# Performance work log

Hardware: AMD Instinct MI355X
Metric: run time of the kernel (lower is better)

Reference implementation:

```python
import jax, jax.numpy as jnp
from jax import lax

D_MODEL = 1024
BATCH = 16
SEQ = 4096
DEPTH = 1
DEC_BATCH = 128
DEC_SEQ = 1
PAST_LEN = 8192

HEAD_DIM = 64
HEADS_PER_GROUP = 4
DIL_GROUPS = ((128, 1), (512, 4), (2048, 16))
N_HEADS_A = HEADS_PER_GROUP * len(DIL_GROUPS)
D_ATTN = N_HEADS_A * HEAD_DIM
D_GMLP = 512
GMLP_GROUPS = 4
GMLP_GROUP_DIM = D_GMLP // GMLP_GROUPS
CHUNK = 128
D_FF = 2816
N_ADA = 9
EPS = 1e-6
IN_SPLITS = (D_ATTN, 2 * D_ATTN, 3 * D_ATTN, 3 * D_ATTN + D_GMLP, 3 * D_ATTN + 2 * D_GMLP,
             3 * D_ATTN + 2 * D_GMLP + D_MODEL)
D_IN = 3 * D_ATTN + 2 * D_GMLP + 2 * D_MODEL


def rms_norm(x, g):
    xf = x.astype(jnp.float32)
    r = lax.rsqrt(jnp.mean(xf * xf, axis=-1, keepdims=True) + EPS)
    return (xf * r).astype(x.dtype) * g


def layer_norm(x, g, b):
    xf = x.astype(jnp.float32)
    mu = jnp.mean(xf, axis=-1, keepdims=True)
    var = jnp.mean(jnp.square(xf - mu), axis=-1, keepdims=True)
    return ((xf - mu) * lax.rsqrt(var + EPS)).astype(x.dtype) * g + b


def swiglu(h, w_up, w_down):
    a, b = jnp.split(h @ w_up, 2, axis=-1)
    return (jax.nn.silu(a) * b) @ w_down


def dilated_attn_prompt(q, k, v, window, dil):
    B, S, H, dh = q.shape
    nk = window // dil
    span = nk * dil
    s_pad = -(-S // span) * span
    nb = s_pad // span

    def to_blocks(t):
        t = jnp.pad(t, ((0, 0), (0, s_pad - S), (0, 0), (0, 0)))
        return t.reshape(B, nb, nk, dil, H, dh).transpose(0, 3, 4, 1, 2, 5)

    def with_prev(t):
        prev = jnp.pad(t, ((0, 0), (0, 0), (0, 0), (1, 0), (0, 0), (0, 0)))[:, :, :, :-1]
        return jnp.concatenate([prev, t], axis=4)

    qb = to_blocks(q)
    k2 = with_prev(to_blocks(k))
    v2 = with_prev(to_blocks(v))
    s = jnp.einsum("brhnid,brhnjd->brhnij", qb, k2,
                   preferred_element_type=jnp.float32) * (dh ** -0.5)
    i = jnp.arange(nk)[:, None]
    j = jnp.arange(2 * nk)[None, :]
    band = (j >= i) & (j <= i + nk)
    not_before_start = (jnp.arange(nb) > 0)[:, None, None] | (j >= nk)[None]
    mask = band[None] & not_before_start
    s = jnp.where(mask, s, -jnp.inf)
    lse = jax.nn.logsumexp(s, axis=-1)
    p = jnp.exp(s - lse[..., None]).astype(v.dtype)
    o = jnp.einsum("brhnij,brhnjd->brhnid", p, v2)
    o = o.transpose(0, 3, 4, 1, 2, 5).reshape(B, s_pad, H, dh)[:, :S]
    lse = lse.transpose(0, 3, 4, 1, 2).reshape(B, s_pad, H)[:, :S]
    return o, lse


def dilated_attn_sample(q, k_all, v_all, window, dil):
    Bd, T, H, dh = q.shape
    L = k_all.shape[1] - T
    nk = window // dil
    idx = (L + jnp.arange(T))[:, None] - dil * jnp.arange(nk + 1)[None, :]
    valid = idx >= 0
    idx = jnp.maximum(idx, 0)
    kg = k_all[:, idx]
    vg = v_all[:, idx]
    s = jnp.einsum("bthd,btkhd->bthk", q, kg,
                   preferred_element_type=jnp.float32) * (dh ** -0.5)
    s = jnp.where(valid[None, :, None, :], s, -jnp.inf)
    lse = jax.nn.logsumexp(s, axis=-1)
    p = jnp.exp(s - lse[..., None]).astype(v_all.dtype)
    o = jnp.einsum("bthk,btkhd->bthd", p, vg)
    return o, lse


def token_mix(h, caches, w_in, w_ba, w_bb, w_o, v_ln_g, v_ln_b, w_s, b_s):
    B, T, _ = h.shape
    proj = h @ w_in
    q, k, v, u, vb, ga, gb = jnp.split(proj, IN_SPLITS, axis=-1)
    shp = (B, T, N_HEADS_A, HEAD_DIM)
    q, k, v = q.reshape(shp), k.reshape(shp), v.reshape(shp)

    outs, lses, kv_states = [], [], []
    for g, (win, dil) in enumerate(DIL_GROUPS):
        sl = slice(g * HEADS_PER_GROUP, (g + 1) * HEADS_PER_GROUP)
        kv_new = jnp.stack([k[:, :, sl], v[:, :, sl]], axis=2)
        if caches is None:
            kv_all = kv_new
            o, lse = dilated_attn_prompt(q[:, :, sl], k[:, :, sl], v[:, :, sl], win, dil)
        else:
            kv_all = jnp.concatenate([caches[g], kv_new], axis=1)
            o, lse = dilated_attn_sample(q[:, :, sl], kv_all[:, :, 0], kv_all[:, :, 1], win, dil)
        kv_states.append(kv_all[:, kv_all.shape[1] - min(win, kv_all.shape[1]):])
        outs.append(o)
        lses.append(lse)
    wts = jax.nn.softmax(jnp.stack(lses, axis=0), axis=0)
    attn = (jnp.stack(outs, axis=0) * wts[..., None].astype(h.dtype))
    attn = attn.transpose(1, 2, 0, 3, 4).reshape(B, T, D_ATTN)

    vn = layer_norm(vb, v_ln_g, v_ln_b)
    ws = w_s * jnp.tril(jnp.ones((CHUNK, CHUNK), w_s.dtype))
    if caches is None:
        vc = vn.reshape(B, T // CHUNK, CHUNK, GMLP_GROUPS, GMLP_GROUP_DIM)
        mixed = jnp.einsum("gij,bcjgd->bcigd", ws, vc) + b_s.T[None, None, :, :, None]
        v_state = vn[:, T - CHUNK:]
    else:
        vc = vn.reshape(B, T, GMLP_GROUPS, GMLP_GROUP_DIM)
        mixed = jnp.einsum("gij,bjgd->bigd", ws[:, :T, :T], vc) + b_s[:, :T].T[None, :, :, None]
        v_state = vn
    gm = u * mixed.reshape(B, T, D_GMLP)

    merged = jax.nn.sigmoid(ga) * (attn @ w_ba) + jax.nn.sigmoid(gb) * (gm @ w_bb)
    return merged @ w_o, (kv_states[0], kv_states[1], kv_states[2], v_state)


def decoder_layer(x, c, caches, ada_w, ada_b, norm_g, ffn1_up, ffn1_down, w_in, w_ba, w_bb, w_o,
                  v_ln_g, v_ln_b, w_s, b_s, ffn2_up, ffn2_down):
    B = c.shape[0]
    mod = (jax.nn.silu(c) @ ada_w + ada_b).reshape(B, N_ADA, D_MODEL)[:, None]

    def pre(i, t):
        return rms_norm(t, norm_g[i]) * (1 + mod[:, :, 3 * i + 1]) + mod[:, :, 3 * i]

    x = x + 0.5 * mod[:, :, 2] * swiglu(pre(0, x), ffn1_up, ffn1_down)
    y, states = token_mix(pre(1, x), caches, w_in, w_ba, w_bb, w_o, v_ln_g, v_ln_b, w_s, b_s)
    x = x + mod[:, :, 5] * y
    x = x + 0.5 * mod[:, :, 8] * swiglu(pre(2, x), ffn2_up, ffn2_down)
    return x, states


def setup_inputs(seed: int = 0) -> dict:
    key = jax.random.key(seed)
    ks = jax.random.split(key, 24)
    f32 = jnp.float32

    def nrm(k, shape, scale):
        return jax.random.normal(k, shape, f32) * scale

    lens = [min(w, PAST_LEN) for w, _ in DIL_GROUPS]
    return {
        "x_prompt": nrm(ks[0], (BATCH, SEQ, D_MODEL), 1.0),
        "x_sample": nrm(ks[1], (DEC_BATCH, DEC_SEQ, D_MODEL), 1.0),
        "c_prompt": nrm(ks[2], (BATCH, D_MODEL), 1.0),
        "c_sample": nrm(ks[3], (DEC_BATCH, D_MODEL), 1.0),
        "cache_kv_g0": nrm(ks[4], (DEPTH, DEC_BATCH, lens[0], 2, HEADS_PER_GROUP, HEAD_DIM), 1.0),
        "cache_kv_g1": nrm(ks[5], (DEPTH, DEC_BATCH, lens[1], 2, HEADS_PER_GROUP, HEAD_DIM), 1.0),
        "cache_kv_g2": nrm(ks[6], (DEPTH, DEC_BATCH, lens[2], 2, HEADS_PER_GROUP, HEAD_DIM), 1.0),
        "ada_w": nrm(ks[7], (DEPTH, D_MODEL, N_ADA * D_MODEL), 0.5 * D_MODEL ** -0.5),
        "ada_b": nrm(ks[8], (DEPTH, N_ADA * D_MODEL), 0.02),
        "norm_g": 1.0 + nrm(ks[9], (DEPTH, 3, D_MODEL), 0.02),
        "ffn1_up": nrm(ks[10], (DEPTH, D_MODEL, 2 * D_FF), D_MODEL ** -0.5),
        "ffn1_down": nrm(ks[11], (DEPTH, D_FF, D_MODEL), D_FF ** -0.5),
        "w_in": nrm(ks[12], (DEPTH, D_MODEL, D_IN), D_MODEL ** -0.5),
        "w_branch_a": nrm(ks[13], (DEPTH, D_ATTN, D_MODEL), D_ATTN ** -0.5),
        "w_branch_b": nrm(ks[14], (DEPTH, D_GMLP, D_MODEL), D_GMLP ** -0.5),
        "w_out": nrm(ks[15], (DEPTH, D_MODEL, D_MODEL), D_MODEL ** -0.5),
        "v_ln_g": 1.0 + nrm(ks[16], (DEPTH, D_GMLP), 0.02),
        "v_ln_b": nrm(ks[17], (DEPTH, D_GMLP), 0.02),
        "w_spatial": nrm(ks[18], (DEPTH, GMLP_GROUPS, CHUNK, CHUNK), CHUNK ** -0.5),
        "b_spatial": 1.0 + nrm(ks[19], (DEPTH, GMLP_GROUPS, CHUNK), 0.02),
        "ffn2_up": nrm(ks[20], (DEPTH, D_MODEL, 2 * D_FF), D_MODEL ** -0.5),
        "ffn2_down": nrm(ks[21], (DEPTH, D_FF, D_MODEL), D_FF ** -0.5),
        "final_g": 1.0 + nrm(ks[22], (D_MODEL,), 0.02),
    }


def reference(x_prompt, x_sample, c_prompt, c_sample, cache_kv_g0, cache_kv_g1, cache_kv_g2,
              ada_w, ada_b, norm_g, ffn1_up, ffn1_down, w_in, w_branch_a, w_branch_b, w_out,
              v_ln_g, v_ln_b, w_spatial, b_spatial, ffn2_up, ffn2_down, final_g):
    hp, hs = x_prompt, x_sample
    st_p, st_s = [], []
    for l in range(DEPTH):
        weights = (ada_w[l], ada_b[l], norm_g[l], ffn1_up[l], ffn1_down[l], w_in[l], w_branch_a[l],
                   w_branch_b[l], w_out[l], v_ln_g[l], v_ln_b[l], w_spatial[l], b_spatial[l],
                   ffn2_up[l], ffn2_down[l])
        hp, sp = decoder_layer(hp, c_prompt, None, *weights)
        hs, ss = decoder_layer(hs, c_sample, (cache_kv_g0[l], cache_kv_g1[l], cache_kv_g2[l]), *weights)
        st_p.append(sp)
        st_s.append(ss)
    y_prompt = rms_norm(hp, final_g)
    y_sample = rms_norm(hs, final_g)
    kv_g0_prompt = jnp.stack([s[0] for s in st_p])
    kv_g1_prompt = jnp.stack([s[1] for s in st_p])
    kv_g2_prompt = jnp.stack([s[2] for s in st_p])
    vrows_prompt = jnp.stack([s[3] for s in st_p])
    kv_g0_sample = jnp.stack([s[0] for s in st_s])
    kv_g1_sample = jnp.stack([s[1] for s in st_s])
    kv_g2_sample = jnp.stack([s[2] for s in st_s])
    vrows_sample = jnp.stack([s[3] for s in st_s])
    return (y_prompt, y_sample, kv_g0_prompt, kv_g1_prompt, kv_g2_prompt, vrows_prompt,
            kv_g0_sample, kv_g1_sample, kv_g2_sample, vrows_sample)
```

## Files before the change

### kernel.hip

```cpp
#include <hip/hip_runtime.h>
#include <cstdio>
#include <cstdint>

#define LAS __attribute__((address_space(3)))
#define GAS __attribute__((address_space(1)))
typedef unsigned short bf16_t;
typedef short bf16x8 __attribute__((ext_vector_type(8)));
typedef short s16x4 __attribute__((ext_vector_type(4)));
typedef float f32x4 __attribute__((ext_vector_type(4)));
typedef float f32x2 __attribute__((ext_vector_type(2)));
typedef float f32x16 __attribute__((ext_vector_type(16)));
typedef unsigned u32x4 __attribute__((ext_vector_type(4)));
typedef unsigned u32x2 __attribute__((ext_vector_type(2)));
typedef GAS unsigned gu32;

#ifndef SIMPLE_GEMM
#define SIMPLE_GEMM 0
#endif

constexpr int D = 1024, NB = 16, SEQ = 4096, MP = NB * SEQ  , DB = 128  , MPAD = MP + 256;
constexpr int FF = 2816, DIN = 5376, DATT = 768, DG = 512, KAG = DATT + DG  , NADA = 9 * D;
constexpr int NMOD = NB + DB;
constexpr float EPS = 1e-6f;
constexpr size_t O_YP = 0, O_YS = 67108864, O_KV0P = 67239936, O_KV1P = 68288512, O_KV2P = 72482816, O_VRP = 89260032,
// ... 409 lines not shown

#define RLX_AGENT __ATOMIC_RELAXED, __HIP_MEMORY_SCOPE_AGENT
#define LDS_WAIT() asm volatile("s_waitcnt lgkmcnt(0)" ::: "memory")
#define VM_WAIT() asm volatile("s_waitcnt vmcnt(0)" ::: "memory")

#define XB_TMO      128
#define XB_XCNT(j)  (256  + 64 * (j))
#define XB_XSUB(j)  (1280 + 64 * (j))
#define XB_XGEN(j)  (2304 + 64 * (j))
#define XB_TOP      3328
#define XB_TOPGEN   3392
#define XCD_BAR_WORDS 3456
#define XB_SPIN_CAP (1u << 18)

__device__ __forceinline__ unsigned xb_ld(unsigned* p)              { return __hip_atomic_load(p, __ATOMIC_RELAXED, __HIP_MEMORY_SCOPE_AGENT); }
__device__ __forceinline__ unsigned xb_add(unsigned* p, unsigned v) { return __hip_atomic_fetch_add(p, v, __ATOMIC_RELAXED, __HIP_MEMORY_SCOPE_AGENT); }
__device__ __forceinline__ unsigned xb_xcc_id() { return (unsigned)__builtin_amdgcn_s_getreg((3 << 11) | 20) & 0xFu; }
#define XB_SPIN(cond, bar) do { unsigned _sp = 0; while (cond) { __builtin_amdgcn_s_sleep(1); \
    if ((++_sp & 255u) == 0u) { if (xb_ld(&(bar)[XB_TMO])) break; if (_sp > XB_SPIN_CAP) { atomicAdd(&(bar)[XB_TMO], 1u); break; } } } } while (0)

struct XcdBarrier {
    unsigned* bar; unsigned x;
    volatile LAS unsigned* st;
};

__device__ __forceinline__ XcdBarrier xcd_barrier_post(unsigned* bar, volatile LAS unsigned* st) {
    XcdBarrier b; b.bar = bar; b.x = xb_xcc_id(); b.st = st;
    if (threadIdx.x == 0) (void)xb_add(&bar[XB_XCNT(b.x)], 1u);
    return b;
}
__device__ __forceinline__ void xcd_barrier_complete(unsigned* bar, unsigned x, unsigned& nloc, unsigned& nx) {
    const unsigned G = gridDim.x * gridDim.y * gridDim.z;
    unsigned sum, cnt, mine, sp = 0u;
    for (;;) {
        sum = 0u; cnt = 0u; mine = 0u;
#pragma unroll
        for (unsigned j = 0; j < 16; ++j) { const unsigned c = xb_ld(&bar[XB_XCNT(j)]); sum += c; cnt += (c > 0u) ? 1u : 0u; mine = (j == x) ? c : mine; }
        if (sum == G) break;
        __builtin_amdgcn_s_sleep(1);
        if ((++sp & 255u) == 0u) { if (xb_ld(&bar[XB_TMO])) break; if (sp > XB_SPIN_CAP) { atomicAdd(&bar[XB_TMO], 1u); break; } }
    }
    nloc = mine > 0u ? mine : 1u; nx = cnt > 0u ? cnt : 1u;
}

__device__ __forceinline__ void xcd_barrier(const XcdBarrier& b) {
    asm volatile("s_waitcnt vmcnt(0)" ::: "memory");
    __syncthreads();
    if (threadIdx.x == 0) {
        unsigned* bar = b.bar;
        __builtin_amdgcn_s_waitcnt(0);
        unsigned nloc = b.st[0], nx = b.st[1];
        if (nloc == 0u) { xcd_barrier_complete(bar, b.x, nloc, nx); b.st[0] = nloc; b.st[1] = nx; }
        const unsigned old = xb_add(&bar[XB_XSUB(b.x)], 1u);
        const unsigned gen = old / nloc;
        if (old + 1u == (gen + 1u) * nloc) {
            __builtin_amdgcn_fence(__ATOMIC_RELEASE, "agent");
            asm volatile("s_waitcnt vmcnt(0)" ::: "memory");
            const unsigned og = xb_add(&bar[XB_TOP], 1u);
            const unsigned tg = og / nx;
            if (og + 1u == (tg + 1u) * nx) xb_add(&bar[XB_TOPGEN], 1u);
            else XB_SPIN(xb_ld(&bar[XB_TOPGEN]) == tg, bar);
            __builtin_amdgcn_fence(__ATOMIC_ACQUIRE, "agent");
            xb_add(&bar[XB_XGEN(b.x)], 1u);
            asm volatile("s_waitcnt vmcnt(0)" ::: "memory");
        } else {
            XB_SPIN(xb_ld(&bar[XB_XGEN(b.x)]) == gen, bar);
            __builtin_amdgcn_fence(__ATOMIC_ACQUIRE, "agent");
            asm volatile("s_waitcnt vmcnt(0)" ::: "memory");
        }
    }
    __syncthreads();
}

__device__ __forceinline__ float wave_sum(float v) {
#pragma unroll
    for (int o = 1; o < 64; o <<= 1) v += __shfl_xor(v, o);
    return v;
}
__device__ __forceinline__ float wave_max(float v) {
#pragma unroll
    for (int o = 1; o < 64; o <<= 1) v = fmaxf(v, __shfl_xor(v, o));
    return v;
}
__device__ __forceinline__ unsigned offb(unsigned row, unsigned ch) { return 256u * row + 16u * (ch ^ (((row & 3u) << 2) | ((row >> 2) & 3u))); }
typedef short v4i16_t __attribute__((ext_vector_type(4)));
__device__ __forceinline__ s16x4 tr_read(LAS unsigned char* p) { return __builtin_bit_cast(s16x4, __builtin_amdgcn_ds_read_tr16_b64_v4i16((LAS v4i16_t*)p)); }
__device__ __forceinline__ int crow(int reg, int h) { return (reg & 3) + 8 * (reg >> 2) + 4 * h; }
#define MFMA32(a, b, c) __builtin_amdgcn_mfma_f32_32x32x16_bf16((a), (b), (c), 0, 0, 0)
#define MFMA16(a, b, c) __builtin_amdgcn_mfma_f32_16x16x32_bf16((a), (b), (c), 0, 0, 0)

struct Args { const float* in[23]; float* out; unsigned char* ws; int ph_lo, ph_hi, li, pad; };

__device__ __forceinline__ void p0_transpose_item(const float* W, int K, int N, bf16_t* WT, int ldt, int koff, int mode, LAS float* scr, int item, int lane) {
    const int nblk = N / 32, kb = item / nblk, nb = item % nblk, k0 = 64 * kb, n0 = 32 * nb;
#pragma unroll 8
    for (int i = 0; i < 32; ++i) { const int kk = 2 * i + (lane >> 5); scr[kk * 33 + (lane & 31)] = W[(size_t)(k0 + kk) * N + n0 + (lane & 31)]; }
    LDS_WAIT(); asm volatile("" ::: "memory");
    int rbase = n0;
    if (mode == 1) { const int j = n0 >= FF ? n0 - FF : n0; rbase = 256 * (j >> 7) + (j & 127) + (n0 >= FF ? 128 : 0); }
    const int c = lane & 7;
#pragma unroll
    for (int j = 0; j < 4; ++j) { const int n = (lane >> 3) + 8 * j; const LAS float* s = scr + (8 * c) * 33 + n;
        u32x4 o; o.x = cvt_pk_bf16(s[0 * 33], s[1 * 33]); o.y = cvt_pk_bf16(s[2 * 33], s[3 * 33]); o.z = cvt_pk_bf16(s[4 * 33], s[5 * 33]); o.w = cvt_pk_bf16(s[6 * 33], s[7 * 33]);
        *(u32x4*)(WT + (size_t)(rbase + n) * ldt + koff + k0 + 8 * c) = o; }
    LDS_WAIT(); asm volatile("" ::: "memory");
}
struct KvCopy {
    const float *c0, *c1, *c2; float* out;
    static constexpr int NJ = 4, HR0 = DB * 128 * 2, HR1 = DB * 512 * 2, HR2 = DB * 2048 * 2, WC0 = HR0 / NJ, WC1 = HR1 / NJ, WC2 = HR2 / NJ, WCT = WC0 + WC1 + WC2;
    __device__ __forceinline__ unsigned locate(int wck, int lane, const char*& src, char*& dst) const {
        const float* c; size_t ob; int L;
        if (wck < WC0) { c = c0; ob = O_KV0S; L = 128; } else if (wck < WC0 + WC1) { wck -= WC0; c = c1; ob = O_KV1S; L = 512; } else { wck -= WC0 + WC1; c = c2; ob = O_KV2S; L = 2048; }
        const size_t off = (size_t)wck * (NJ * 1024) + lane * 16 + 2048;
        src = (const char*)c + 2048 + off; dst = (char*)(out + ob) + off;
        unsigned mask = 0u;
#pragma unroll
        for (int j = 0; j < NJ; ++j) { const int hr = wck * NJ + j; if (wck < WC2 && (((hr >> 1) & (L - 1)) != L - 1)) mask |= 1u << j; }
        return mask;
    }
    __device__ __forceinline__ void run(int first, int j0, int j1, int wave, int lane) const {
        for (int j = j0; j < j1; j += 2) {
            const char *sa, *sb; char *da, *db;
            const int wa = first + wave + 8 * j, wb = wa + 8; const bool hb = j + 1 < j1;
            const unsigned ma = __builtin_amdgcn_readfirstlane(locate(wa, lane, sa, da)), mb = hb ? __builtin_amdgcn_readfirstlane(locate(wb, lane, sb, db)) : 0u;
            f32x4 va[NJ], vb[NJ];
#pragma unroll
            for (int q = 0; q < NJ; ++q) { if (ma & (1u << q)) va[q] = __builtin_nontemporal_load((const f32x4*)(sa + (q * 1024 - 2048))); if (mb & (1u << q)) vb[q] = __builtin_nontemporal_load((const f32x4*)(sb + (q * 1024 - 2048))); }
#pragma unroll
            for (int q = 0; q < NJ; ++q) { if (ma & (1u << q)) __builtin_nontemporal_store(va[q], (f32x4*)(da + (q * 1024 - 2048))); if (mb & (1u << q)) __builtin_nontemporal_store(vb[q], (f32x4*)(db + (q * 1024 - 2048))); }
        }
    }
};
constexpr int KV_PER_PHASE = KvCopy::WCT / 4, KV_PER_CU = KV_PER_PHASE / 256, KV_PER_WAVE = KV_PER_CU / 8;
static_assert(KV_PER_PHASE * 4 == KvCopy::WCT && KV_PER_CU * 256 == KV_PER_PHASE && KV_PER_WAVE * 8 == KV_PER_CU, "KV copy split");
template <int NBF>
__device__ __forceinline__ void skinny_dot(f32x4 (&acc)[NBF], const bf16_t* ap, const bf16_t* bp0, const bf16_t* bp1, int nsteps) {
    for (int s = 0; s < nsteps; s += 8) {
        bf16x8 a[8], b0[8], b1[8];
#pragma unroll
        for (int j = 0; j < 8; ++j) { a[j] = *(const bf16x8*)(ap + (s + j) * 32); b0[j] = *(const bf16x8*)(bp0 + (s + j) * 32); if (NBF > 1) b1[j] = *(const bf16x8*)(bp1 + (s + j) * 32); }
#pragma unroll
        for (int j = 0; j < 8; ++j) { acc[0] = MFMA16(b0[j], a[j], acc[0]); if (NBF > 1) acc[1] = MFMA16(b1[j], a[j], acc[1]); }
    }
}

__device__ __forceinline__ void norm_mod_rows(const float* X, const float* XSmp, const float* gain, const float* mod, int idx, bf16_t* XN, int gw, int NGW, int lane) {
    for (int blk = gw; blk < MP / 32 + DB; blk += NGW) {
        const bool smp = blk >= MP / 32;
        const int b = smp ? NB + (blk - MP / 32) : (blk >> 7);
        const float* mp = mod + (size_t)b * NADA + (3 * idx) * D;
        f32x4 ca[4], cs[4];
#pragma unroll
        for (int j = 0; j < 4; ++j) { const int col = 4 * lane + 256 * j; const f32x4 gg = *(const f32x4*)(gain + col), sc = *(const f32x4*)(mp + D + col); ca[j] = gg * (sc + 1.0f); cs[j] = *(const f32x4*)(mp + col); }
        const int nrows = smp ? 1 : 32;
        const float* src = smp ? XSmp + (size_t)(blk - MP / 32) * D : X + (size_t)blk * 32 * D;
        bf16_t* dst = XN + (smp ? (size_t)(MP + blk - MP / 32) : (size_t)blk * 32) * D;
        for (int rr = 0; rr < nrows; ++rr) {
            f32x4 v[4]; float ss = 0.f;
#pragma unroll
            for (int j = 0; j < 4; ++j) { v[j] = *(const f32x4*)(src + (size_t)rr * D + 4 * lane + 256 * j); ss += (v[j][0] * v[j][0] + v[j][1] * v[j][1]) + (v[j][2] * v[j][2] + v[j][3] * v[j][3]); }
            const float r = __builtin_amdgcn_rsqf(wave_sum(ss) * (1.0f / D) + EPS);
#pragma unroll
            for (int j = 0; j < 4; ++j) { const f32x4 o = v[j] * r * ca[j] + cs[j]; u32x2 w; w.x = cvt_pk_bf16(o[0], o[1]); w.y = cvt_pk_bf16(o[2], o[3]); *(u32x2*)(dst + (size_t)rr * D + 4 * lane + 256 * j) = w; }
        }
    }
}
__device__ __forceinline__ void final_norm_rows(float* Y, const float* XSmp, float* YS, const float* gain, int gw, int NGW, int lane) {
    f32x4 cg[4];
#pragma unroll
    for (int j = 0; j < 4; ++j) cg[j] = *(const f32x4*)(gain + 4 * lane + 256 * j);
    for (int blk = gw; blk < MP / 32 + DB; blk += NGW) {
        const bool smp = blk >= MP / 32;
        const int nrows = smp ? 1 : 32;
        const float* src = smp ? XSmp + (size_t)(blk - MP / 32) * D : Y + (size_t)blk * 32 * D;
        float* dst = smp ? YS + (size_t)(blk - MP / 32) * D : Y + (size_t)blk * 32 * D;
        for (int rr = 0; rr < nrows; ++rr) {
            f32x4 v[4]; float ss = 0.f;
#pragma unroll
            for (int j = 0; j < 4; ++j) { v[j] = *(const f32x4*)(src + (size_t)rr * D + 4 * lane + 256 * j); ss += (v[j][0] * v[j][0] + v[j][1] * v[j][1]) + (v[j][2] * v[j][2] + v[j][3] * v[j][3]); }
            const float r = __builtin_amdgcn_rsqf(wave_sum(ss) * (1.0f / D) + EPS);
#pragma unroll
            for (int j = 0; j < 4; ++j) *(f32x4*)(dst + (size_t)rr * D + 4 * lane + 256 * j) = v[j] * r * cg[j];
        }
    }
}

struct AttnUnit { int hp, g, b, dsh, r, n, head0; size_t tok0; };
__device__ __forceinline__ AttnUnit attn_decode(int unit) {
    AttnUnit a; a.hp = unit & 1; const int rn = (unit >> 1) & 31, gb = unit >> 6; a.g = gb % 3; a.b = gb / 3;
    a.dsh = 2 * a.g; const int dil = 1 << a.dsh; a.r = rn & (dil - 1); a.n = rn >> a.dsh; a.tok0 = (size_t)a.b * SEQ + a.r; a.head0 = 4 * a.g + 2 * a.hp; return a;
}
__device__ __forceinline__ void attn_load(const bf16_t* QKV, int unit, int tid, u32x4 (&kreg)[8], u32x4 (&vreg)[8]) {
    const AttnUnit a = attn_decode(unit);
    const int jj_lo = (a.n == 0) ? 128 : 0;
#pragma unroll
    for (int it = 0; it < 8; ++it) {
        const int cid = it * 512 + tid, row = cid >> 4, ch = cid & 15;
        if (row >= jj_lo) {
            const size_t tok = a.tok0 + ((size_t)((a.n - 1) * 128 + row) << a.dsh);
            const bf16_t* src = QKV + tok * 2304 + a.head0 * 64 + ch * 8;
            kreg[it] = *(const u32x4*)(src + DATT); vreg[it] = *(const u32x4*)(src + 2 * DATT);
        }
    }
}
__device__ __forceinline__ void attn_load_q(const bf16_t* QKV, int unit, int wave, int lane, bf16x8 (&qf)[4]) {
    const AttnUnit a = attn_decode(unit);
    const int hsel = wave >> 2, qsub = wave & 3, ql = lane & 31, h = lane >> 5;
    const size_t tokq = a.tok0 + ((size_t)(a.n * 128 + 32 * qsub + ql) << a.dsh);
    const bf16_t* qp = QKV + tokq * 2304 + (a.head0 + hsel) * 64 + 8 * h;
#pragma unroll
    for (int dc = 0; dc < 4; ++dc) qf[dc] = *(const bf16x8*)(qp + 16 * dc);
}
__device__ __forceinline__ void attn_write(LAS unsigned char* lds, int unit, int tid, const u32x4 (&kreg)[8], const u32x4 (&vreg)[8]) {
    const AttnUnit a = attn_decode(unit);
    const int jj_lo = (a.n == 0) ? 128 : 0;
    LAS unsigned char* Kimg = lds; LAS unsigned char* Vimg = lds + 65536;
#pragma unroll
    for (int it = 0; it < 8; ++it) {
        const int cid = it * 512 + tid, row = cid >> 4, ch = cid & 15;
        if (row >= jj_lo) { *(LAS u32x4*)(Kimg + offb(row, ch)) = kreg[it]; *(LAS u32x4*)(Vimg + offb(row, ch)) = vreg[it]; }
    }
}
__device__ __forceinline__ void attn_compute(LAS unsigned char* lds, bf16_t* AG, float* LSE, int unit, int wave, int lane, const bf16x8 (&qf)[4]) {
    const AttnUnit a = attn_decode(unit);
    const int n = a.n;
    LAS unsigned char* Kimg = lds; LAS unsigned char* Vimg = lds + 65536;
    const int hsel = wave >> 2, qsub = wave & 3, ql = lane & 31, h = lane >> 5;
    const int q4 = (lane & 15) >> 2, p4 = lane & 3, blk = (lane >> 4) & 1;
    const size_t tokq = a.tok0 + ((size_t)(n * 128 + 32 * qsub + ql) << a.dsh);
    const float cs = 0.125f * 1.44269504089f;
    f32x16 o0, o1;
#pragma unroll
    for (int i = 0; i < 16; ++i) { o0[i] = 0.f; o1[i] = 0.f; }
    float m = -INFINITY, l = 0.f;
#pragma unroll
    for (int tt = 0; tt < 5; ++tt) {
        const int jt = qsub + tt;
        if (!(n == 0 && jt < 4)) {
            f32x16 s;
#pragma unroll
            for (int i = 0; i < 16; ++i) s[i] = 0.f;
#pragma unroll
            for (int dc = 0; dc < 4; ++dc) { const bf16x8 kf = *(const LAS bf16x8*)(Kimg + offb(32 * jt + ql, hsel * 8 + 2 * dc + h)); s = MFMA32(kf, qf[dc], s); }
            float tm = -INFINITY;
#pragma unroll
            for (int i = 0; i < 16; ++i) { const int kr = crow(i, h); bool ok = true; if (tt == 0) ok = (kr >= ql); if (tt == 4) ok = (kr <= ql); s[i] = ok ? s[i] : -INFINITY; tm = fmaxf(tm, s[i]); }
            tm = fmaxf(tm, __shfl_xor(tm, 32));
            const float mn = fmaxf(m, tm), alpha = __builtin_amdgcn_exp2f((m - mn) * cs), mc = mn * cs;
            m = mn;
            float ps = 0.f;
#pragma unroll
            for (int i = 0; i < 16; ++i) { const float p = __builtin_amdgcn_exp2f(s[i] * cs - mc); s[i] = p; ps += p; }
            l = l * alpha + ps;
#pragma unroll
            for (int i = 0; i < 16; ++i) { o0[i] *= alpha; o1[i] *= alpha; }
#pragma unroll
            for (int ks = 0; ks < 2; ++ks) {
                u32x4 pw;
                pw.x = cvt_pk_bf16(s[8 * ks + 0], s[8 * ks + 1]); pw.y = cvt_pk_bf16(s[8 * ks + 2], s[8 * ks + 3]);
                pw.z = cvt_pk_bf16(s[8 * ks + 4], s[8 * ks + 5]); pw.w = cvt_pk_bf16(s[8 * ks + 6], s[8 * ks + 7]);
                const bf16x8 pf = __builtin_bit_cast(bf16x8, pw);
                const int row0 = 32 * jt + 16 * ks + 4 * h + q4;
#pragma unroll
                for (int c = 0; c < 2; ++c) {
                    const int chv = hsel * 8 + 4 * c + 2 * blk + (p4 >> 1);
                    const s16x4 lo = tr_read(Vimg + offb(row0, chv) + 8 * (p4 & 1)), hi = tr_read(Vimg + offb(row0 + 8, chv) + 8 * (p4 & 1));
                    const bf16x8 vf = __builtin_shufflevector(lo, hi, 0, 1, 2, 3, 4, 5, 6, 7);
                    if (c == 0) o0 = MFMA32(vf, pf, o0); else o1 = MFMA32(vf, pf, o1);
                }
            }
        }
    }
    l += __shfl_xor(l, 32);
    const float inv = 1.0f / l;
    bf16_t* op = AG + tokq * KAG + (a.head0 + hsel) * 64 + 4 * h;
#pragma unroll
    for (int gq = 0; gq < 4; ++gq) {
        u32x2 w0, w1;
        w0.x = cvt_pk_bf16(o0[4 * gq] * inv, o0[4 * gq + 1] * inv); w0.y = cvt_pk_bf16(o0[4 * gq + 2] * inv, o0[4 * gq + 3] * inv);
        w1.x = cvt_pk_bf16(o1[4 * gq] * inv, o1[4 * gq + 1] * inv); w1.y = cvt_pk_bf16(o1[4 * gq + 2] * inv, o1[4 * gq + 3] * inv);
        *(u32x2*)(op + 8 * gq) = w0; *(u32x2*)(op + 32 + 8 * gq) = w1;
    }
    if (h == 0) LSE[tokq * 12 + a.head0 + hsel] = m * 0.125f + __logf(l);
}
__device__ __forceinline__ void attn_prompt_phase(LAS unsigned char* lds, const bf16_t* QKV, bf16_t* AG, float* LSE, int vcu, int G, int tid, int wave, int lane) {
    constexpr int NU = NB * 3 * 32 * 2;
    u32x4 kreg[8], vreg[8]; bf16x8 qn[4], qc[4];
    int u = vcu;
    if (u < NU) { attn_load(QKV, u, tid, kreg, vreg); attn_load_q(QKV, u, wave, lane, qn); }
    while (u < NU) {
        attn_write(lds, u, tid, kreg, vreg);
#pragma unroll
        for (int dc = 0; dc < 4; ++dc) qc[dc] = qn[dc];
        __syncthreads();
        const int un = u + G;
        if (un < NU) { attn_load(QKV, un, tid, kreg, vreg); attn_load_q(QKV, un, wave, lane, qn); }
        attn_compute(lds, AG, LSE, u, wave, lane, qc);
        __syncthreads();
        u = un;
    }
}

__device__ __forceinline__ void gmlp_phase(LAS unsigned char* lds, const bf16_t* VB, const bf16_t* U, const bf16_t* WSP, const float* bsp, const float* lng, const float* lnb, bf16_t* AG, float* out,
                                           int vcu, int G, int wave, int lane) {
    const int grp = wave >> 1, ql = lane & 31, h = lane >> 5, q4 = (lane & 15) >> 2, p4 = lane & 3, blk = (lane >> 4) & 1;
    bf16x8 bw[20];
    {
        const bf16_t* wg = WSP + (size_t)grp * 128 * 128 + 8 * h;
        int idx = 0;
#pragma unroll
        for (int s = 0; s < 8; ++s)
#pragma unroll
            for (int it = s >> 1; it < 4; ++it) { bw[idx] = *(const bf16x8*)(wg + (size_t)(32 * it + ql) * 128 + 16 * s); ++idx; }
    }
    const f32x4 g0 = *(const f32x4*)(lng + 8 * lane), g1 = *(const f32x4*)(lng + 8 * lane + 4), b0 = *(const f32x4*)(lnb + 8 * lane), b1 = *(const f32x4*)(lnb + 8 * lane + 4);
    for (int unit = vcu; unit < NB * 32; unit += G) {
        const int b = unit >> 5, c = unit & 31;
        const size_t tokb = (size_t)b * SEQ + c * 128;
        {
            LAS unsigned char* img = lds + (lane >> 4) * 32768;
            u32x4 xr[16];
#pragma unroll
            for (int jr = 0; jr < 16; ++jr) xr[jr] = *(const u32x4*)(VB + (tokb + 16 * wave + jr) * DG + 8 * lane);
#pragma unroll
            for (int jr = 0; jr < 16; ++jr) {
                const int j = 16 * wave + jr; const u32x4 x = xr[jr];
                f32x4 v0, v1; v0[0] = bflo(x.x); v0[1] = bfhi(x.x); v0[2] = bflo(x.y); v0[3] = bfhi(x.y); v1[0] = bflo(x.z); v1[1] = bfhi(x.z); v1[2] = bflo(x.w); v1[3] = bfhi(x.w);
                const float mean = wave_sum((v0[0] + v0[1]) + (v0[2] + v0[3]) + (v1[0] + v1[1]) + (v1[2] + v1[3])) * (1.0f / DG);
                v0 = v0 - mean; v1 = v1 - mean;
                const float var = wave_sum((v0[0] * v0[0] + v0[1] * v0[1]) + (v0[2] * v0[2] + v0[3] * v0[3]) + (v1[0] * v1[0] + v1[1] * v1[1]) + (v1[2] * v1[2] + v1[3] * v1[3])) * (1.0f / DG);
                const float rstd = __builtin_amdgcn_rsqf(var + EPS);
                v0 = v0 * rstd * g0 + b0; v1 = v1 * rstd * g1 + b1;
                if (c == 31) { float* vo = out + O_VRP + ((size_t)b * 128 + j) * DG + 8 * lane; *(f32x4*)vo = v0; *(f32x4*)(vo + 4) = v1; }
                u32x4 w; w.x = cvt_pk_bf16(v0[0], v0[1]); w.y = cvt_pk_bf16(v0[2], v0[3]); w.z = cvt_pk_bf16(v1[0], v1[1]); w.w = cvt_pk_bf16(v1[2], v1[3]);
                *(LAS u32x4*)(img + offb(j, lane & 15)) = w;
// ... 93 lines not shown
        v0 = v0 - mean; v1 = v1 - mean;
        const float var = wave_sum((v0[0] * v0[0] + v0[1] * v0[1]) + (v0[2] * v0[2] + v0[3] * v0[3]) + (v1[0] * v1[0] + v1[1] * v1[1]) + (v1[2] * v1[2] + v1[3] * v1[3])) * (1.0f / DG);
        const float rstd = __builtin_amdgcn_rsqf(var + EPS);
        v0 = v0 * rstd * *(const f32x4*)(lng + 8 * lane) + *(const f32x4*)(lnb + 8 * lane); v1 = v1 * rstd * *(const f32x4*)(lng + 8 * lane + 4) + *(const f32x4*)(lnb + 8 * lane + 4);
        float* vo = out + O_VRS + (size_t)b * DG + 8 * lane; *(f32x4*)vo = v0; *(f32x4*)(vo + 4) = v1;
        const float w00 = wsp[(size_t)grp * 128 * 128], b00 = bsp[grp * 128];
        const f32x4 u0 = *(const f32x4*)(pr + 2304 + 8 * lane), u1 = *(const f32x4*)(pr + 2304 + 8 * lane + 4);
        const f32x4 m0 = u0 * (v0 * w00 + b00), m1 = u1 * (v1 * w00 + b00);
        u32x4 w; w.x = cvt_pk_bf16(m0[0], m0[1]); w.y = cvt_pk_bf16(m0[2], m0[3]); w.z = cvt_pk_bf16(m1[0], m1[1]); w.w = cvt_pk_bf16(m1[2], m1[3]);
        *(u32x4*)(AG + (size_t)(MP + b) * KAG + DATT + 8 * lane) = w;
    }
    __syncthreads();
}


#define INP(k) (args.in[k])
#define WSB(off) ((bf16_t*)(ws + (off)))
#define WSF(off) ((float*)(ws + (off)))
#define x_prompt INP(0)
#define x_sample INP(1)
#define c_prompt INP(2)
#define c_sample INP(3)
#define cache0 INP(4)
#define cache1 INP(5)
#define cache2 INP(6)
#define ada_w INP(7)
#define ada_b INP(8)
#define norm_g INP(9)
#define ffn1_up INP(10)
#define ffn1_down INP(11)
#define w_in INP(12)
#define w_ba INP(13)
#define w_bb INP(14)
#define w_out INP(15)
#define v_ln_g INP(16)
#define v_ln_b INP(17)
#define w_sp INP(18)
#define b_sp INP(19)
#define ffn2_up INP(20)
#define ffn2_down INP(21)
#define final_g INP(22)
#define W1U WSB(WS_W1U)
#define W1D WSB(WS_W1D)
#define WIN WSB(WS_WIN)
#define WAB WSB(WS_WAB)
#define WO WSB(WS_WO)
#define W2U WSB(WS_W2U)
#define W2D WSB(WS_W2D)
#define ADAW WSB(WS_ADAW)
#define AADA WSB(WS_AADA)
#define MOD WSF(WS_MOD)
#define WSP WSB(WS_WSP)
#define XS WSF(WS_XS)
#define PROJS WSF(WS_PROJS)
#define LSE WSF(WS_LSE)
#define XN WSB(WS_XN)
#define HB WSB(WS_H)
#define QKV WSB(WS_QKV)
#define UB WSB(WS_U)
#define VBB WSB(WS_VB)
#define SA WSB(WS_SA)
#define SB WSB(WS_SB)
#define AG WSB(WS_AG)
#define MG WSB(WS_MG)
#define YP (out + O_YP)
#define SH1 WSB(WS_SH1)
#define SH2 WSB(WS_SH2)
#define BIAS1 WSF(WS_BIAS1)
#define BIAS2 WSF(WS_BIAS2)
#define RSS1 WSF(WS_RSS1)
#define RSS2 WSF(WS_RSS2)
#define LANE_VARS() int tidv = threadIdx.x; asm volatile("" : "+v"(tidv)); const int lane = tidv & 63, fr = lane & 15, fq = lane >> 4; const size_t gt = (size_t)vcu * (NWAVES * 64) + tidv; (void)lane; (void)fr; (void)fq; (void)gt
__global__ void __launch_bounds__(NWAVES * 64, 2) fwd_kernel(Args args) {
    extern __shared__ __attribute__((aligned(16))) unsigned char lds_raw[];
    LAS unsigned char* lds = (LAS unsigned char*)lds_raw;
    const int tid = threadIdx.x, wave = __builtin_amdgcn_readfirstlane(tid >> 6);
    const int G = gridDim.x, bx = blockIdx.x;
    const int vcu = (G % 8 == 0) ? (bx % 8) * (G / 8) + bx / 8 : bx;
    const int gw = vcu * NWAVES + wave, NGW = G * NWAVES;
    const size_t NT = (size_t)G * (NWAVES * 64);
    unsigned char* ws = args.ws;
    unsigned* ctl = (unsigned*)(ws + WS_CTL);
    for (int u = tid; u < (LDS_BYTES - LDSCTL_OFF) / 4; u += NWAVES * 64) ((LAS unsigned*)(lds + LDSCTL_OFF))[u] = 0u;
    __syncthreads();
    volatile LAS unsigned* MISC = (volatile LAS unsigned*)(lds + MISC_OFF);
    XcdBarrier bar; bar.bar = ctl + CW_BAR; bar.x = 0; bar.st = nullptr;
    bar = xcd_barrier_post(ctl + CW_BAR + args.li * XCD_BAR_WORDS, MISC + 8);
#define GRID_BAR() xcd_barrier(bar)
    const int lo = args.ph_lo, hi = args.ph_hi;
#define IN(k) (lo <= (k) && (k) < hi)
#define BOTH(k) (IN(k) && IN((k) + 1))
    float* const out = args.out;
#define KV_BEFORE(KVQ) do { const KvCopy kc{cache0, cache1, cache2, out}; \
        if (G == 256) kc.run((KVQ) * KV_PER_PHASE + vcu * KV_PER_CU, 0, (KV_PER_WAVE * (vcu & 3)) / 3, wave, lane); \
        else for (int w0 = (KVQ) * KV_PER_PHASE + vcu * 8; w0 < ((KVQ) + 1) * KV_PER_PHASE; w0 += G * 8) kc.run(w0, 0, 1, wave, lane); } while (0)
#define KV_AFTER(KVQ) do { const KvCopy kc{cache0, cache1, cache2, out}; \
        if (G == 256) kc.run((KVQ) * KV_PER_PHASE + vcu * KV_PER_CU, (KV_PER_WAVE * (vcu & 3)) / 3, KV_PER_WAVE, wave, lane); } while (0)
#if SIMPLE_GEMM
#define RUN_GEMM(EPI, g, S, E) pg8::gemm_simple<EPI, pg8::StaticOrder>(g, S, E)
#else
#define RUN_GEMM(EPI, g, S, E) pg8::gemm_phase<EPI, pg8::StaticOrder, true, true>(lds + RING_OFF, g, S, E)
#endif

    if (IN(0)) {
        LANE_VARS();
        LAS float* scr = (LAS float*)(lds + RING_OFF + wave * 16384);
        constexpr int I_ADA = (D / 64) * (NADA / 32), I_UP = (D / 64) * (2 * FF / 32), I_DN = (FF / 64) * (D / 32), I_IN = (D / 64) * (DIN / 32), I_A = (DATT / 64) * (D / 32), I_B = (DG / 64) * (D / 32), I_O = (D / 64) * (D / 32);
        constexpr int NITEMS = I_ADA + 2 * I_UP + 2 * I_DN + I_IN + I_A + I_B + I_O;
        for (int it = gw; it < NITEMS; it += NGW) {
            int r = it;
            if (r < I_ADA) { p0_transpose_item(ada_w, D, NADA, ADAW, D, 0, 0, scr, r, lane); continue; } r -= I_ADA;
            if (r < I_UP) { p0_transpose_item(ffn1_up, D, 2 * FF, W1U, D, 0, 1, scr, r, lane); continue; } r -= I_UP;
            if (r < I_DN) { p0_transpose_item(ffn1_down, FF, D, W1D, FF, 0, 0, scr, r, lane); continue; } r -= I_DN;
            if (r < I_IN) { p0_transpose_item(w_in, D, DIN, WIN, D, 0, 0, scr, r, lane); continue; } r -= I_IN;
            if (r < I_A) { p0_transpose_item(w_ba, DATT, D, WAB, KAG, 0, 0, scr, r, lane); continue; } r -= I_A;
            if (r < I_B) { p0_transpose_item(w_bb, DG, D, WAB, KAG, DATT, 0, scr, r, lane); continue; } r -= I_B;
            if (r < I_O) { p0_transpose_item(w_out, D, D, WO, D, 0, 0, scr, r, lane); continue; } r -= I_O;
            if (r < I_UP) { p0_transpose_item(ffn2_up, D, 2 * FF, W2U, D, 0, 1, scr, r, lane); continue; } r -= I_UP;
            p0_transpose_item(ffn2_down, FF, D, W2D, FF, 0, 0, scr, r, lane);
        }
        for (size_t i = gt; i < (size_t)NMOD * D / 4; i += NT) {
            const f32x4 c = (i < (size_t)NB * D / 4) ? ((const f32x4*)c_prompt)[i] : ((const f32x4*)c_sample)[i - (size_t)NB * D / 4];
            u32x2 w; w.x = cvt_pk_bf16(siluf_(c[0]), siluf_(c[1])); w.y = cvt_pk_bf16(siluf_(c[2]), siluf_(c[3]));
            ((u32x2*)AADA)[i] = w;
        }
        for (size_t i = gt; i < 3 * D / 4; i += NT) ((f32x4*)WSF(WS_NG))[i] = ((const f32x4*)norm_g)[i];
        for (size_t i = gt; i < (size_t)4 * 128 * 128 / 4; i += NT) {
            const int j0 = (int)(i & 31) * 4, rr = (int)(i >> 5) & 127;
            const f32x4 v = ((const f32x4*)w_sp)[i];
            u32x2 w; w.x = cvt_pk_bf16(j0 <= rr ? v[0] : 0.f, j0 + 1 <= rr ? v[1] : 0.f); w.y = cvt_pk_bf16(j0 + 2 <= rr ? v[2] : 0.f, j0 + 3 <= rr ? v[3] : 0.f);
            ((u32x2*)WSP)[i] = w;
        }
        if (BOTH(0)) GRID_BAR();
    }

    if (IN(1)) {
        LANE_VARS();
        for (int it = vcu; it < NADA / 16; it += G)
            for (int rb = wave; rb < NMOD / 16; rb += NWAVES) {
                f32x4 acc[1]; acc[0] = (f32x4){0.f, 0.f, 0.f, 0.f};
                const bf16_t* bp = ADAW + (size_t)(16 * it + fr) * D + 8 * fq;
                skinny_dot<1>(acc, AADA + (size_t)(16 * rb + fr) * D + 8 * fq, bp, bp, D / 32);
                const int col = 16 * it + 4 * fq;
                const f32x4 mv = acc[0] + *(const f32x4*)(ada_b + col); *(f32x4*)(MOD + (size_t)(16 * rb + fr) * NADA + col) = mv;
                if ((col >= 3 * D && col < 4 * D) || (col >= 6 * D && col < 7 * D)) {
                    u32x2 w; w.x = cvt_pk_bf16(mv[0], mv[1]); w.y = cvt_pk_bf16(mv[2], mv[3]);
                    *(u32x2*)((col < 4 * D ? SH1 : SH2) + (size_t)(16 * rb + fr) * D + (col & (D - 1))) = w; }
            }
        if (BOTH(1)) GRID_BAR();
    }

    if (IN(2)) {
        LANE_VARS();
        for (int it = vcu; it < (DIN + 2 * FF) / 16; it += G) {
            const bool two = it >= DIN / 16; const int nb = two ? it - DIN / 16 : it, ncol = two ? 2 * FF : DIN;
            const bf16_t* wt = two ? W2U : WIN; const bf16_t* sh = two ? SH2 : SH1; float* bo = two ? BIAS2 : BIAS1;
            for (int rb = wave; rb < NMOD / 16; rb += NWAVES) {
                f32x4 acc[1]; acc[0] = (f32x4){0.f, 0.f, 0.f, 0.f};
                const bf16_t* bp = wt + (size_t)(16 * nb + fr) * D + 8 * fq;
                skinny_dot<1>(acc, sh + (size_t)(16 * rb + fr) * D + 8 * fq, bp, bp, D / 32);
                *(f32x4*)(bo + (size_t)(16 * rb + fr) * ncol + 16 * nb + 4 * fq) = acc[0];
            }
        }
        norm_mod_rows(x_prompt, x_sample, norm_g, MOD, 0, XN, gw, NGW, lane);
        if (BOTH(2)) GRID_BAR();
    }

#define FFN_UP_PHASE(WU, DEFN) do { \
        for (int it = vcu; it < FF / 16; it += G) {                                      \
            const int j0 = 16 * it, ra0 = 256 * (j0 >> 7) + (j0 & 127), ra = ra0 + fr, srow = 16 * wave + fr; \
            f32x4 acc[2]; acc[0] = (f32x4){0.f, 0.f, 0.f, 0.f}; acc[1] = acc[0]; \
            const size_t row = (size_t)MP + srow; \
            skinny_dot<2>(acc, XN + row * D + 8 * fq, (WU) + (size_t)ra * D + 8 * fq, (WU) + (size_t)(ra + 128) * D + 8 * fq, D / 32); \
            if (DEFN) { const float r = __builtin_amdgcn_rsqf(RSS2[row] * (1.0f / D) + EPS); const float* bp = BIAS2 + (size_t)(NB + srow) * (2 * FF) + ra0 + 4 * fq; \
                acc[0] = acc[0] * r + *(const f32x4*)bp; acc[1] = acc[1] * r + *(const f32x4*)(bp + 128); } \
            u32x2 w; w.x = cvt_pk_bf16(siluf_(acc[0][0]) * acc[1][0], siluf_(acc[0][1]) * acc[1][1]); w.y = cvt_pk_bf16(siluf_(acc[0][2]) * acc[1][2], siluf_(acc[0][3]) * acc[1][3]); \
            *(u32x2*)(HB + row * FF + j0 + 4 * fq) = w; } \
        pg8::Gemm g{XN, (WU), MP, 2 * FF, D}; pg8::StaticOrder S; S.init(MP, 2 * FF, G, bx); pg8::EpiUp<DEFN> E{ws}; \
        RUN_GEMM(pg8::EpiUp<DEFN>, g, S, E); } while (0)
#define SKINNY_RESID(BASES, GIDX, GS, NORMO, GAINP, SCIDX, RSSP) do { \
            const f32x4 gv = *(const f32x4*)(MOD + (size_t)(NB + srow) * NADA + (GIDX) * D + col) * (GS); \
            const f32x4 xv = *(const f32x4*)((BASES) + (size_t)srow * D + col) + gv * acc[0]; \
            *(f32x4*)(XS + (size_t)srow * D + col) = xv; \
            if (NORMO) { const f32x4 ca = *(const f32x4*)((GAINP) + col) * (*(const f32x4*)(MOD + (size_t)(NB + srow) * NADA + (SCIDX) * D + col) + 1.0f), xa = xv * ca; \
                u32x2 w; w.x = cvt_pk_bf16(xa[0], xa[1]); w.y = cvt_pk_bf16(xa[2], xa[3]); *(u32x2*)(XN + (size_t)(MP + srow) * D + col) = w; \
                float ss = (xv[0] * xv[0] + xv[1] * xv[1]) + (xv[2] * xv[2] + xv[3] * xv[3]); ss += __shfl_xor(ss, 16); ss += __shfl_xor(ss, 32); \
                if (fq == 0) atomicAdd((RSSP) + MP + srow, ss); } } while (0)
#define FFN_DOWN_PHASE(WD, BASEP, BASES, GIDX, NORMO, NIDX, GAINP, SCIDX, RSSP) do { \
        for (int it = vcu; it < D / 16; it += G) { \
            f32x4 acc[1]; acc[0] = (f32x4){0.f, 0.f, 0.f, 0.f}; \
            const int srow = 16 * wave + fr, col = 16 * it + 4 * fq; \
            const bf16_t* bp = (WD) + (size_t)(16 * it + fr) * FF + 8 * fq; \
            skinny_dot<1>(acc, HB + (size_t)(MP + srow) * FF + 8 * fq, bp, bp, FF / 32); \
            SKINNY_RESID(BASES, GIDX, 0.5f, NORMO, GAINP, SCIDX, RSSP); } \
        pg8::Gemm g{HB, (WD), MP, D, FF}; pg8::StaticOrder S; S.init(MP, D, G, bx); typedef pg8::EpiResid<NORMO, GIDX, 1, NIDX> EpiR; EpiR E{(BASEP), YP, ws}; \
        RUN_GEMM(EpiR, g, S, E); } while (0)

    if (IN(3)) { LANE_VARS(); FFN_UP_PHASE(W1U, false); if (BOTH(3)) GRID_BAR(); }
    if (IN(4)) { LANE_VARS(); KV_BEFORE(0); FFN_DOWN_PHASE(W1D, x_prompt, x_sample, 2, true, 1, norm_g + D, 4, RSS1); KV_AFTER(0); if (BOTH(4)) GRID_BAR(); }


    if (IN(6)) {
        LANE_VARS();
        for (int it = vcu; it < DIN / 16; it += G) {
            f32x4 acc[1]; acc[0] = (f32x4){0.f, 0.f, 0.f, 0.f};
            const int srow = 16 * wave + fr, col = 16 * it + 4 * fq;
            const bf16_t* bp = WIN + (size_t)(16 * it + fr) * D + 8 * fq;
            skinny_dot<1>(acc, XN + (size_t)(MP + srow) * D + 8 * fq, bp, bp, D / 32);
            acc[0] = acc[0] * __builtin_amdgcn_rsqf(RSS1[MP + srow] * (1.0f / D) + EPS) + *(const f32x4*)(BIAS1 + (size_t)(NB + srow) * DIN + col);
            *(f32x4*)(PROJS + (size_t)srow * DIN + col) = acc[0];
            if (col >= DATT && col < 3 * DATT) {
                const int isv = col >= 2 * DATT ? 1 : 0, cc = col - (isv ? 2 * DATT : DATT), g = cc >> 8, L = 128 << (2 * g);
                const size_t ob = (g == 0 ? O_KV0S : (g == 1 ? O_KV1S : O_KV2S)) + ((size_t)srow * L + (L - 1)) * 512 + isv * 256 + (cc & 255);
                *(f32x4*)(out + ob) = acc[0];
            }
        }
        pg8::Gemm g{XN, WIN, MP, DIN, D}; pg8::StaticOrder S; S.init(MP, DIN, G, bx); pg8::EpiProj E{ws, out};
        RUN_GEMM(pg8::EpiProj, g, S, E);
        if (BOTH(6)) GRID_BAR();
    }

    if (IN(7)) {
        LANE_VARS();
        attn_prompt_phase(lds + RING_OFF, QKV, AG, LSE, vcu, G, tidv, wave, lane);
        gmlp_phase(lds + RING_OFF, VBB, UB, WSP, b_sp, v_ln_g, v_ln_b, AG, out, vcu, G, wave, lane);
        for (int u = vcu; u < DB; u += G) sample_unit(lds, PROJS, cache0, cache1, cache2, w_sp, b_sp, v_ln_g, v_ln_b, AG, out, u, tidv, wave, lane);
        if (BOTH(7)) GRID_BAR();
    }

    if (IN(8)) {
        LANE_VARS();
        for (size_t i = gt; i < (size_t)MP * 96; i += NT) {
            const size_t t = i / 96; const int ch = (int)(i - t * 96), head = ch >> 3, hh = head & 3, g = head >> 2;
            const float l0 = LSE[t * 12 + hh], l1 = LSE[t * 12 + 4 + hh], l2 = LSE[t * 12 + 8 + hh], m = fmaxf(l0, fmaxf(l1, l2));
            const float e0 = __expf(l0 - m), e1 = __expf(l1 - m), e2 = __expf(l2 - m);
            const float w = (g == 0 ? e0 : (g == 1 ? e1 : e2)) / (e0 + e1 + e2);
            u32x4* p = (u32x4*)(AG + t * KAG + ch * 8); const u32x4 v = *p;
            u32x4 o; o.x = cvt_pk_bf16(bflo(v.x) * w, bfhi(v.x) * w); o.y = cvt_pk_bf16(bflo(v.y) * w, bfhi(v.y) * w); o.z = cvt_pk_bf16(bflo(v.z) * w, bfhi(v.z) * w); o.w = cvt_pk_bf16(bflo(v.w) * w, bfhi(v.w) * w);
            *p = o;
        }
        if (BOTH(8)) GRID_BAR();
    }

    if (IN(9)) {
        LANE_VARS();
        KV_BEFORE(1);
        for (int it = vcu; it < D / 16; it += G) {
            f32x4 a0[1], a1[1]; a0[0] = (f32x4){0.f, 0.f, 0.f, 0.f}; a1[0] = a0[0];
            const int srow = 16 * wave + fr, col = 16 * it + 4 * fq;
            const bf16_t* bp = WAB + (size_t)(16 * it + fr) * KAG + 8 * fq; const bf16_t* ap = AG + (size_t)(MP + srow) * KAG + 8 * fq;
            skinny_dot<1>(a0, ap, bp, bp, DATT / 32);
            skinny_dot<1>(a1, ap + DATT, bp + DATT, bp + DATT, DG / 32);
            const f32x4 ga = *(const f32x4*)(PROJS + (size_t)srow * DIN + 3328 + col), gb = *(const f32x4*)(PROJS + (size_t)srow * DIN + 4352 + col);
            u32x2 w; w.x = cvt_pk_bf16(sigmoidf_(ga[0]) * a0[0][0] + sigmoidf_(gb[0]) * a1[0][0], sigmoidf_(ga[1]) * a0[0][1] + sigmoidf_(gb[1]) * a1[0][1]);
            w.y = cvt_pk_bf16(sigmoidf_(ga[2]) * a0[0][2] + sigmoidf_(gb[2]) * a1[0][2], sigmoidf_(ga[3]) * a0[0][3] + sigmoidf_(gb[3]) * a1[0][3]);
            *(u32x2*)(MG + (size_t)(MP + srow) * D + col) = w;
        }
        pg8::Gemm g{AG, WAB, MP, D, KAG}; pg8::StaticOrder S; S.init(MP, D, G, bx); pg8::EpiMerge E{ws};
        RUN_GEMM(pg8::EpiMerge, g, S, E);
        KV_AFTER(1);
        if (BOTH(9)) GRID_BAR();
    }

    if (IN(10)) {
        LANE_VARS();
        KV_BEFORE(2);
        for (int it = vcu; it < D / 16; it += G) {
            f32x4 acc[1]; acc[0] = (f32x4){0.f, 0.f, 0.f, 0.f};
            const int srow = 16 * wave + fr, col = 16 * it + 4 * fq;
            const bf16_t* bp = WO + (size_t)(16 * it + fr) * D + 8 * fq;
            skinny_dot<1>(acc, MG + (size_t)(MP + srow) * D + 8 * fq, bp, bp, D / 32);
            SKINNY_RESID(XS, 5, 1.0f, true, norm_g + 2 * D, 7, RSS2);
        }
        pg8::Gemm g{MG, WO, MP, D, D}; pg8::StaticOrder S; S.init(MP, D, G, bx); typedef pg8::EpiResid<true, 5, 2, 2> EpiR; EpiR E{YP, YP, ws};
        RUN_GEMM(EpiR, g, S, E);
        KV_AFTER(2);
        if (BOTH(10)) GRID_BAR();
    }


    if (IN(12)) { LANE_VARS(); FFN_UP_PHASE(W2U, true); if (BOTH(12)) GRID_BAR(); }
    if (IN(13)) { LANE_VARS(); KV_BEFORE(3); FFN_DOWN_PHASE(W2D, YP, XS, 8, false, 1, norm_g, 0, RSS1); KV_AFTER(3); if (BOTH(13)) GRID_BAR(); }

    if (IN(14)) { LANE_VARS(); final_norm_rows(YP, XS, out + O_YS, final_g, gw, NGW, lane); }
#undef IN
#undef BOTH
}

extern "C" void kernel_launch(void* const* d_in, const int* in_sizes, int n_in, void* d_out, int out_size, void* d_ws, size_t ws_size, hipStream_t stream) {
    static int grid = 0;
    if (grid == 0) {
        if (n_in != 23 || in_sizes[0] != MP * D || (size_t)out_size != O_END || ws_size < WS_END) {
            fprintf(stderr, "kernel_launch: unexpected shapes: n_in %d, in0 %d, out %d, ws %zu (need %zu); nothing launched\n", n_in, n_in > 0 ? in_sizes[0] : -1, out_size, ws_size, (size_t)WS_END); grid = -1; return; }
        int dev = 0, cus = 0, per_cu = 0;
        if (hipGetDevice(&dev) != hipSuccess || hipDeviceGetAttribute(&cus, hipDeviceAttributeMultiprocessorCount, dev) != hipSuccess) { fprintf(stderr, "kernel_launch: device query failed\n"); grid = -1; return; }
        if (hipFuncSetAttribute((const void*)fwd_kernel, hipFuncAttributeMaxDynamicSharedMemorySize, LDS_BYTES) != hipSuccess) { fprintf(stderr, "kernel_launch: hipFuncSetAttribute failed\n"); grid = -1; return; }
        if (hipOccupancyMaxActiveBlocksPerMultiprocessor(&per_cu, (const void*)fwd_kernel, NWAVES * 64, LDS_BYTES) != hipSuccess || per_cu < 1)
            fprintf(stderr, "kernel_launch: note: occupancy query reports %d workgroups per CU\n", per_cu);
        (void)hipGetLastError();
        grid = cus;
    }
    if (grid < 0) return;
    if (hipMemsetAsync((char*)d_ws + WS_CTL, 0, CTL_ZERO_BYTES, stream) != hipSuccess) { fprintf(stderr, "kernel_launch: hipMemsetAsync failed\n"); return; }
    Args a{};
    for (int i = 0; i < 23; ++i) a.in[i] = (const float*)d_in[i];
    a.out = (float*)d_out; a.ws = (unsigned char*)d_ws;
    for (int li = 0; li < N_LAUNCHES; ++li) {
        a.ph_lo = SEGS[2 * li]; a.ph_hi = SEGS[2 * li + 1]; a.li = li; a.pad = 0;
        hipLaunchKernelGGL(fwd_kernel, dim3(grid), dim3(NWAVES * 64), LDS_BYTES, stream, a);
        const hipError_t le = hipPeekAtLastError();
        if (le != hipSuccess) { fprintf(stderr, "kernel_launch: launch %d failed: %s\n", li, hipGetErrorName(le)); break; }
    }
}
```

Measured before the change: 4.130 ms.

## Split phase-2 waves between norm-mod rows and skinny bias GEMM; batch row loads

Phase 2 now gives waves 0-3 of each block the RMSNorm+modulation of the prompt and sample rows, while waves 4-7 compute the skinny adaLN bias products over a flattened (column-block, row-block) index. Before, every wave did the bias products first and then the norm pass. The norm loops also load four rows at a time, and the final norm loads two, giving more memory-level parallelism. The final norm handles sample rows in pairs so half as many blocks are needed. Risks are imbalance between the two wave halves and more register pressure.

```diff
diff --git a/kernel.hip b/kernel.hip
--- a/kernel.hip
+++ b/kernel.hip
@@ -585,16 +585,31 @@
         f32x4 ca[4], cs[4];
 #pragma unroll
         for (int j = 0; j < 4; ++j) { const int col = 4 * lane + 256 * j; const f32x4 gg = *(const f32x4*)(gain + col), sc = *(const f32x4*)(mp + D + col); ca[j] = gg * (sc + 1.0f); cs[j] = *(const f32x4*)(mp + col); }
-        const int nrows = smp ? 1 : 32;
-        const float* src = smp ? XSmp + (size_t)(blk - MP / 32) * D : X + (size_t)blk * 32 * D;
-        bf16_t* dst = XN + (smp ? (size_t)(MP + blk - MP / 32) : (size_t)blk * 32) * D;
-        for (int rr = 0; rr < nrows; ++rr) {
+        if (smp) {
+            const float* src = XSmp + (size_t)(blk - MP / 32) * D; bf16_t* dst = XN + (size_t)(MP + blk - MP / 32) * D;
             f32x4 v[4]; float ss = 0.f;
 #pragma unroll
-            for (int j = 0; j < 4; ++j) { v[j] = *(const f32x4*)(src + (size_t)rr * D + 4 * lane + 256 * j); ss += (v[j][0] * v[j][0] + v[j][1] * v[j][1]) + (v[j][2] * v[j][2] + v[j][3] * v[j][3]); }
+            for (int j = 0; j < 4; ++j) { v[j] = *(const f32x4*)(src + 4 * lane + 256 * j); ss += (v[j][0] * v[j][0] + v[j][1] * v[j][1]) + (v[j][2] * v[j][2] + v[j][3] * v[j][3]); }
             const float r = __builtin_amdgcn_rsqf(wave_sum(ss) * (1.0f / D) + EPS);
 #pragma unroll
-            for (int j = 0; j < 4; ++j) { const f32x4 o = v[j] * r * ca[j] + cs[j]; u32x2 w; w.x = cvt_pk_bf16(o[0], o[1]); w.y = cvt_pk_bf16(o[2], o[3]); *(u32x2*)(dst + (size_t)rr * D + 4 * lane + 256 * j) = w; }
+            for (int j = 0; j < 4; ++j) { const f32x4 o = v[j] * r * ca[j] + cs[j]; u32x2 w; w.x = cvt_pk_bf16(o[0], o[1]); w.y = cvt_pk_bf16(o[2], o[3]); *(u32x2*)(dst + 4 * lane + 256 * j) = w; }
+        } else {
+            const float* src = X + (size_t)blk * 32 * D; bf16_t* dst = XN + (size_t)blk * 32 * D;
+            for (int rr = 0; rr < 32; rr += 4) {
+                f32x4 v[4][4]; float ss[4];
+#pragma unroll
+                for (int q = 0; q < 4; ++q)
+#pragma unroll
+                    for (int j = 0; j < 4; ++j) v[q][j] = *(const f32x4*)(src + (size_t)(rr + q) * D + 4 * lane + 256 * j);
+#pragma unroll
+                for (int q = 0; q < 4; ++q) { ss[q] = 0.f;
+#pragma unroll
+                    for (int j = 0; j < 4; ++j) ss[q] += (v[q][j][0] * v[q][j][0] + v[q][j][1] * v[q][j][1]) + (v[q][j][2] * v[q][j][2] + v[q][j][3] * v[q][j][3]); }
+#pragma unroll
+                for (int q = 0; q < 4; ++q) { const float r = __builtin_amdgcn_rsqf(wave_sum(ss[q]) * (1.0f / D) + EPS);
+#pragma unroll
+                    for (int j = 0; j < 4; ++j) { const f32x4 o = v[q][j] * r * ca[j] + cs[j]; u32x2 w; w.x = cvt_pk_bf16(o[0], o[1]); w.y = cvt_pk_bf16(o[2], o[3]); *(u32x2*)(dst + (size_t)(rr + q) * D + 4 * lane + 256 * j) = w; } }
+            }
         }
     }
 }
@@ -602,18 +617,21 @@
     f32x4 cg[4];
 #pragma unroll
     for (int j = 0; j < 4; ++j) cg[j] = *(const f32x4*)(gain + 4 * lane + 256 * j);
-    for (int blk = gw; blk < MP / 32 + DB; blk += NGW) {
+    for (int blk = gw; blk < MP / 32 + DB / 2; blk += NGW) {
         const bool smp = blk >= MP / 32;
-        const int nrows = smp ? 1 : 32;
-        const float* src = smp ? XSmp + (size_t)(blk - MP / 32) * D : Y + (size_t)blk * 32 * D;
-        float* dst = smp ? YS + (size_t)(blk - MP / 32) * D : Y + (size_t)blk * 32 * D;
-        for (int rr = 0; rr < nrows; ++rr) {
-            f32x4 v[4]; float ss = 0.f;
-#pragma unroll
-            for (int j = 0; j < 4; ++j) { v[j] = *(const f32x4*)(src + (size_t)rr * D + 4 * lane + 256 * j); ss += (v[j][0] * v[j][0] + v[j][1] * v[j][1]) + (v[j][2] * v[j][2] + v[j][3] * v[j][3]); }
-            const float r = __builtin_amdgcn_rsqf(wave_sum(ss) * (1.0f / D) + EPS);
-#pragma unroll
-            for (int j = 0; j < 4; ++j) *(f32x4*)(dst + (size_t)rr * D + 4 * lane + 256 * j) = v[j] * r * cg[j];
+        const int nrows = smp ? 2 : 32;
+        const float* src = smp ? XSmp + (size_t)(blk - MP / 32) * 2 * D : Y + (size_t)blk * 32 * D;
+        float* dst = smp ? YS + (size_t)(blk - MP / 32) * 2 * D : Y + (size_t)blk * 32 * D;
+        for (int rr = 0; rr < nrows; rr += 2) {
+            f32x4 v[2][4]; float ss[2];
+#pragma unroll
+            for (int q = 0; q < 2; ++q) { ss[q] = 0.f;
+#pragma unroll
+                for (int j = 0; j < 4; ++j) { v[q][j] = *(const f32x4*)(src + (size_t)(rr + q) * D + 4 * lane + 256 * j); ss[q] += (v[q][j][0] * v[q][j][0] + v[q][j][1] * v[q][j][1]) + (v[q][j][2] * v[q][j][2] + v[q][j][3] * v[q][j][3]); } }
+#pragma unroll
+            for (int q = 0; q < 2; ++q) { const float r = __builtin_amdgcn_rsqf(wave_sum(ss[q]) * (1.0f / D) + EPS);
+#pragma unroll
+                for (int j = 0; j < 4; ++j) *(f32x4*)(dst + (size_t)(rr + q) * D + 4 * lane + 256 * j) = v[q][j] * r * cg[j]; }
         }
     }
 }
@@ -1013,17 +1031,19 @@
 
     if (IN(2)) {
         LANE_VARS();
-        for (int it = vcu; it < (DIN + 2 * FF) / 16; it += G) {
-            const bool two = it >= DIN / 16; const int nb = two ? it - DIN / 16 : it, ncol = two ? 2 * FF : DIN;
-            const bf16_t* wt = two ? W2U : WIN; const bf16_t* sh = two ? SH2 : SH1; float* bo = two ? BIAS2 : BIAS1;
-            for (int rb = wave; rb < NMOD / 16; rb += NWAVES) {
+        if (wave < 4) norm_mod_rows(x_prompt, x_sample, norm_g, MOD, 0, XN, vcu * 4 + wave, G * 4, lane);
+        else {
+            constexpr int NCB = (DIN + 2 * FF) / 16, NRB = NMOD / 16;
+            for (int wi = vcu * 4 + (wave - 4); wi < NCB * NRB; wi += G * 4) {
+                const int it = wi / NRB, rb = wi - it * NRB;
+                const bool two = it >= DIN / 16; const int nb = two ? it - DIN / 16 : it, ncol = two ? 2 * FF : DIN;
+                const bf16_t* wt = two ? W2U : WIN; const bf16_t* sh = two ? SH2 : SH1; float* bo = two ? BIAS2 : BIAS1;
                 f32x4 acc[1]; acc[0] = (f32x4){0.f, 0.f, 0.f, 0.f};
                 const bf16_t* bp = wt + (size_t)(16 * nb + fr) * D + 8 * fq;
                 skinny_dot<1>(acc, sh + (size_t)(16 * rb + fr) * D + 8 * fq, bp, bp, D / 32);
                 *(f32x4*)(bo + (size_t)(16 * rb + fr) * ncol + 16 * nb + 4 * fq) = acc[0];
             }
         }
-        norm_mod_rows(x_prompt, x_sample, norm_g, MOD, 0, XN, gw, NGW, lane);
         if (BOTH(2)) GRID_BAR();
     }
 
```

Measured after the change: 4.096 ms. No clear change (-0.8%).
